# Kernel optimization log

Hardware: AMD Instinct MI355X
Metric: run time of the kernel (lower is better)

## Reference

```python
import functools
import jax, jax.numpy as jnp
from jax import lax

D_MODEL = 1024
BATCH = 2
SEQ = 16384
DEPTH = 4
DEC_BATCH = 16
DEC_SEQ = 32
PAST_LEN = 2048

CHUNK = 64
Q_BLOCK = 128
MIX_WIDTH = D_MODEL
SB_WIDTH = MIX_WIDTH // 2
RET_WIDTH = MIX_WIDTH - SB_WIDTH
SB_HEAD_DIM = 64
SB_HEADS = SB_WIDTH // SB_HEAD_DIM
RET_HEAD_DIM = 128
RET_HEADS = RET_WIDTH // RET_HEAD_DIM
IN_SPLITS = (SB_WIDTH, 2 * SB_WIDTH, 3 * SB_WIDTH, 3 * SB_WIDTH + RET_WIDTH,
             3 * SB_WIDTH + 2 * RET_WIDTH, 3 * SB_WIDTH + 3 * RET_WIDTH)
IN_WIDTH = 3 * SB_WIDTH + 4 * RET_WIDTH
D_FF = ((8 * D_MODEL + 3 * 256 - 1) // (3 * 256)) * 256
N_MOD = 6
ROPE_BASE = 10000.0
EPS = 1e-6


def rms_norm(x, g):
    xf = x.astype(jnp.float32)
    y = xf * lax.rsqrt(jnp.mean(xf * xf, axis=-1, keepdims=True) + EPS)
    return (y * g.astype(jnp.float32)).astype(x.dtype)


def rotary(x, pos):
    half = x.shape[-1] // 2
    inv = ROPE_BASE ** (-jnp.arange(half, dtype=jnp.float32) / half)
    ang = pos.astype(jnp.float32)[:, None] * inv[None, :]
    cos, sin = jnp.cos(ang)[:, None, :], jnp.sin(ang)[:, None, :]
    xf = x.astype(jnp.float32)
    x1, x2 = xf[..., :half], xf[..., half:]
    return jnp.concatenate([x1 * cos - x2 * sin, x1 * sin + x2 * cos], axis=-1).astype(x.dtype)


def retention_log_decay():
    return jnp.log1p(-jnp.exp2(-5.0 - jnp.arange(RET_HEADS, dtype=jnp.float32)))


def modulation(c, w_ada, b_ada):
    mod = jax.nn.silu(c) @ w_ada + b_ada
    return tuple(m[:, None, :] for m in jnp.split(mod, N_MOD, axis=-1))


def project_heads(h, w_in, pos):
    B, T, _ = h.shape
    q_sb, k_sb, v_sb, q_r, k_r, v_r, gate = jnp.split(h @ w_in, IN_SPLITS, axis=-1)
    q_sb = q_sb.reshape(B, T, SB_HEADS, SB_HEAD_DIM)
    k_sb = k_sb.reshape(B, T, SB_HEADS, SB_HEAD_DIM)
    v_sb = v_sb.reshape(B, T, SB_HEADS, SB_HEAD_DIM)
    q_r = rotary(q_r.reshape(B, T, RET_HEADS, RET_HEAD_DIM), pos)
    k_r = rotary(k_r.reshape(B, T, RET_HEADS, RET_HEAD_DIM), pos) * (RET_HEAD_DIM ** -0.5)
    v_r = v_r.reshape(B, T, RET_HEADS, RET_HEAD_DIM)
    return q_sb, k_sb, v_sb, q_r, k_r, v_r, gate


def stick_breaking_weights(z, mask, cum):
    log_1m = jnp.where(mask, jax.nn.log_sigmoid(-z), 0.0)
    between = lax.cumsum(log_1m, axis=3, reverse=True) - log_1m + cum[..., None]
    w = jnp.where(mask, jnp.exp(jax.nn.log_sigmoid(z) + between), 0.0)
    return w, jnp.sum(log_1m, axis=3)


def stick_breaking_prompt(q, k, v):
    B, S, H, d = q.shape
    scale = d ** -0.5
    local = jnp.arange(Q_BLOCK)
    diag_mask = local[None, :] < local[:, None]

    def query_block(i):
        qi = lax.dynamic_slice_in_dim(q, i * Q_BLOCK, Q_BLOCK, axis=1)

        def cond(carry):
            return carry[0] >= 0

        def body(carry):
            j, acc, cum = carry
            kj = lax.dynamic_slice_in_dim(k, j * Q_BLOCK, Q_BLOCK, axis=1)
            vj = lax.dynamic_slice_in_dim(v, j * Q_BLOCK, Q_BLOCK, axis=1)
            z = jnp.einsum('bqhd,bkhd->bhqk', qi, kj, preferred_element_type=jnp.float32) * scale
            mask = jnp.logical_or(j < i, diag_mask)
            w, block_sum = stick_breaking_weights(z, mask, cum)
            acc = acc + jnp.einsum('bhqk,bkhd->bqhd', w, vj.astype(jnp.float32))
            return j - 1, acc, cum + block_sum

        init = (i, jnp.zeros((B, Q_BLOCK, H, d), jnp.float32),
                jnp.zeros((B, H, Q_BLOCK), jnp.float32))
        _, acc, _ = lax.while_loop(cond, body, init)
        return acc.astype(q.dtype)

    blocks = lax.map(query_block, jnp.arange(S // Q_BLOCK, dtype=jnp.int32))
    return blocks.transpose(1, 0, 2, 3, 4).reshape(B, S, H, d)


def stick_breaking_dense(q, k, v, q_pos, k_pos):
    z = jnp.einsum('bqhd,bkhd->bhqk', q, k, preferred_element_type=jnp.float32) * (q.shape[-1] ** -0.5)
    mask = k_pos[None, :] < q_pos[:, None]
    w, _ = stick_breaking_weights(z, mask, jnp.zeros(z.shape[:3], jnp.float32))
    return jnp.einsum('bhqk,bkhd->bqhd', w, v.astype(jnp.float32)).astype(q.dtype)


def retention_chunk(q, k, v, state, log_gamma):
    L = q.shape[1]
    q, k, v = (a.astype(jnp.float32) for a in (q, k, v))
    idx = jnp.arange(L, dtype=jnp.float32)
    diff = idx[:, None] - idx[None, :]
    decay = jnp.where(diff >= 0, jnp.exp(jnp.maximum(diff, 0.0)[None] * log_gamma[:, None, None]), 0.0)
    scores = jnp.einsum('blhd,bmhd->bhlm', q, k) * decay[None]
    inner = jnp.einsum('bhlm,bmhe->blhe', scores, v)
    q_decay = jnp.exp((idx + 1.0)[:, None] * log_gamma[None, :])
    cross = jnp.einsum('blhd,bhde->blhe', q, state) * q_decay[None, :, :, None]
    k_decay = jnp.exp((L - 1.0 - idx)[:, None] * log_gamma[None, :])
    new_state = (jnp.exp(L * log_gamma)[None, :, None, None] * state
                 + jnp.einsum('blhd,blhe->bhde', k * k_decay[None, :, :, None], v))
    return inner + cross, new_state


def retention_prompt(q, k, v):
    B, S, H, dk = q.shape
    dv = v.shape[-1]
    n_chunks = S // CHUNK
    log_gamma = retention_log_decay()

    def chunks(a):
        return a.reshape(B, n_chunks, CHUNK, H, a.shape[-1]).swapaxes(0, 1)

    def body(state, xs):
        o, state = retention_chunk(xs[0], xs[1], xs[2], state, log_gamma)
        return state, o

    state, o = lax.scan(body, jnp.zeros((B, H, dk, dv), jnp.float32), (chunks(q), chunks(k), chunks(v)))
    return o.swapaxes(0, 1).reshape(B, S, H, dv), state


def core_prompt(q_sb, k_sb, v_sb, q_r, k_r, v_r):
    o_sb = stick_breaking_prompt(q_sb, k_sb, v_sb)
    o_r, st = retention_prompt(q_r, k_r, v_r)
    return o_sb, o_r.astype(q_sb.dtype), (k_sb, v_sb, st.astype(q_sb.dtype))


def core_sample(cache_k, cache_v, state, q_sb, k_sb, v_sb, q_r, k_r, v_r):
    T = q_sb.shape[1]
    past = cache_k.shape[1]
    k_all = jnp.concatenate([cache_k.astype(k_sb.dtype), k_sb], axis=1)
    v_all = jnp.concatenate([cache_v.astype(v_sb.dtype), v_sb], axis=1)
    q_pos = past + jnp.arange(T)
    k_pos = jnp.arange(past + T)
    o_sb = stick_breaking_dense(q_sb, k_all, v_all, q_pos, k_pos)
    o_r, st = retention_chunk(q_r, k_r, v_r, state.astype(jnp.float32), retention_log_decay())
    return o_sb, o_r.astype(q_sb.dtype), (k_sb, v_sb, st.astype(q_sb.dtype))


def merge_heads(o_sb, o_ret, gate, g_sb, g_ret, w_out):
    B, T = o_sb.shape[:2]
    o_sb = rms_norm(o_sb.reshape(B, T, SB_WIDTH), g_sb)
    o_ret = rms_norm(o_ret, g_ret).reshape(B, T, RET_WIDTH) * jax.nn.silu(gate)
    return jnp.concatenate([o_sb, o_ret], axis=-1) @ w_out


def swiglu(h, w_ff_in, w_ff_out):
    g, u = jnp.split(h @ w_ff_in, 2, axis=-1)
    return (jax.nn.silu(g) * u) @ w_ff_out


def trunk_layer(x, c, pos, core, g_mix, g_ffn, w_ada, b_ada, w_in, g_sb, g_ret, w_out, w_ff_in, w_ff_out):
    sh1, sc1, gt1, sh2, sc2, gt2 = modulation(c, w_ada, b_ada)
    h = rms_norm(x, g_mix) * (1 + sc1) + sh1
    q_sb, k_sb, v_sb, q_r, k_r, v_r, gate = project_heads(h, w_in, pos)
    o_sb, o_ret, new_state = core(q_sb, k_sb, v_sb, q_r, k_r, v_r)
    x = x + gt1 * merge_heads(o_sb, o_ret, gate, g_sb, g_ret, w_out)
    h = rms_norm(x, g_ffn) * (1 + sc2) + sh2
    x = x + gt2 * swiglu(h, w_ff_in, w_ff_out)
    return x, new_state


def setup_inputs(seed: int = 0) -> dict:
    key = jax.random.key(seed)
    ks = jax.random.split(key, 18)

    def nrm(k, shape, s=1.0):
        return s * jax.random.normal(k, shape, jnp.float32)

    return {
        'x_prompt': nrm(ks[0], (BATCH, SEQ, D_MODEL)),
        'x_sample': nrm(ks[1], (DEC_BATCH, DEC_SEQ, D_MODEL)),
        'cache_sb_k': nrm(ks[2], (DEPTH, DEC_BATCH, PAST_LEN, SB_HEADS, SB_HEAD_DIM)),
        'cache_sb_v': nrm(ks[3], (DEPTH, DEC_BATCH, PAST_LEN, SB_HEADS, SB_HEAD_DIM)),
        'state_ret': nrm(ks[4], (DEPTH, DEC_BATCH, RET_HEADS, RET_HEAD_DIM, RET_HEAD_DIM), 0.5),
        'c_prompt': nrm(ks[5], (BATCH, D_MODEL)),
        'c_sample': nrm(ks[6], (DEC_BATCH, D_MODEL)),
        'g_norm_mix': 1.0 + nrm(ks[7], (DEPTH, D_MODEL), 0.02),
        'g_norm_ffn': 1.0 + nrm(ks[8], (DEPTH, D_MODEL), 0.02),
        'w_ada': nrm(ks[9], (DEPTH, D_MODEL, N_MOD * D_MODEL), 0.5 * D_MODEL ** -0.5),
        'b_ada': nrm(ks[10], (DEPTH, N_MOD * D_MODEL), 0.02),
        'w_in': nrm(ks[11], (DEPTH, D_MODEL, IN_WIDTH), D_MODEL ** -0.5),
        'g_sb_out': 1.0 + nrm(ks[12], (DEPTH, SB_WIDTH), 0.02),
        'g_ret_out': 1.0 + nrm(ks[13], (DEPTH, RET_HEADS, RET_HEAD_DIM), 0.02),
        'w_out': nrm(ks[14], (DEPTH, MIX_WIDTH, D_MODEL), MIX_WIDTH ** -0.5),
        'w_ff_in': nrm(ks[15], (DEPTH, D_MODEL, 2 * D_FF), D_MODEL ** -0.5),
        'w_ff_out': nrm(ks[16], (DEPTH, D_FF, D_MODEL), D_FF ** -0.5),
        'g_final': 1.0 + nrm(ks[17], (D_MODEL,), 0.02),
    }


def reference(x_prompt, x_sample, cache_sb_k, cache_sb_v, state_ret, c_prompt, c_sample,
              g_norm_mix, g_norm_ffn, w_ada, b_ada, w_in, g_sb_out, g_ret_out, w_out,
              w_ff_in, w_ff_out, g_final):
    pos_p = jnp.arange(x_prompt.shape[1])
    pos_s = cache_sb_k.shape[2] + jnp.arange(x_sample.shape[1])
    xp, xs = x_prompt, x_sample
    kp, vp, rp, ksm, vsm, rsm = [], [], [], [], [], []
    for l in range(DEPTH):
        weights = (g_norm_mix[l], g_norm_ffn[l], w_ada[l], b_ada[l], w_in[l], g_sb_out[l],
                   g_ret_out[l], w_out[l], w_ff_in[l], w_ff_out[l])
        xp, (k_new, v_new, r_new) = trunk_layer(xp, c_prompt, pos_p, core_prompt, *weights)
        kp.append(k_new)
        vp.append(v_new)
        rp.append(r_new)
        core_s = functools.partial(core_sample, cache_sb_k[l], cache_sb_v[l], state_ret[l])
        xs, (k_new, v_new, r_new) = trunk_layer(xs, c_sample, pos_s, core_s, *weights)
        ksm.append(k_new)
        vsm.append(v_new)
        rsm.append(r_new)
    y_prompt = rms_norm(xp, g_final)
    y_sample = rms_norm(xs, g_final)
    return (y_prompt, y_sample, jnp.stack(kp), jnp.stack(vp), jnp.stack(rp),
            jnp.stack(ksm), jnp.stack(vsm), jnp.stack(rsm))
```

## Files before the change

kernel.hip:

```cpp
#include <hip/hip_runtime.h>
#include <hip/hip_cooperative_groups.h>
#include <cstdio>
#include <cstdint>
namespace cg = cooperative_groups;
namespace pg8 {
#define PG8_LAS __attribute__((address_space(3)))
typedef unsigned short bf16_t;
typedef short bf16x8 __attribute__((ext_vector_type(8)));
typedef float f32x4 __attribute__((ext_vector_type(4)));
typedef unsigned u32x4 __attribute__((ext_vector_type(4)));
constexpr int BM = 256, BK = 64, HALF = 128, HTB = HALF * BK * 2  , STAGE_BYTES = 8 * HTB, NXCD = 8, WGM = 8;

__host__ __device__ __forceinline__ int lds_byte(int r, int c) { const int st = (r >> 4) * 2 + (c >> 5), rr = r & 15, cc = c & 31, ob = rr * 64 + cc * 2; return st * 1024 + (ob ^ (((ob >> 9) & 1) << 5)); }
__host__ __device__ __forceinline__ void stage_rc(int b, int& R, int& C) { const int st = b / 1024, sb = b % 1024, swz = sb ^ (((sb >> 9) & 1) << 5); R = (st >> 1) * 16 + swz / 64; C = (st & 1) * 32 + (swz % 64) / 2; }
__host__ __device__ __forceinline__ int perm32(int rho) { const int n = rho >> 4, i = rho & 15; return 8 * (i >> 2) + 4 * n + (i & 3); }

struct Unit { int pm, pn; };
struct Gemm { const bf16_t* A; const bf16_t* Bt; int M, N, K; };

struct StaticOrder {
    int nM, nN, nwg, G, c;
    __host__ __device__ void init(int M, int N, int G_, int c_) { nM = M / BM; nN = N / BM; nwg = nM * nN; G = G_; c = c_; }
    __host__ __device__ bool next(int i, Unit& u) const {
        const long L = (long)i * G + c; if (L >= nwg) return false;
// ... 503 lines not shown
        if (!FINAL) { const float* mr = MOD + (size_t)batch_of(m) * NMOD;
#pragma unroll
            for (int j = 0; j < 4; ++j) { const int c = 4 * lane + 256 * j; sc[j] = *(const f32x4*)(mr + sc_off + c); sh[j] = *(const f32x4*)(mr + sh_off + c); } }
#pragma unroll
        for (int j = 0; j < 4; ++j) ss += (v[j].x * v[j].x + v[j].y * v[j].y) + (v[j].z * v[j].z + v[j].w * v[j].w);
        const float rstd = rsqrtf(wave_sum(ss) * (1.f / DM) + EPS);
        if (FINAL) {
            float* o = P.out + (size_t)m * DM;
#pragma unroll
            for (int j = 0; j < 4; ++j) *(f32x4*)(o + 4 * lane + 256 * j) = v[j] * rstd * g[j];
        } else {
#pragma unroll
            for (int j = 0; j < 4; ++j) { const int c = 4 * lane + 256 * j;
                const f32x4 hh = v[j] * rstd * g[j] * (1.f + sc[j]) + sh[j];
                u32x2 w; w.x = pk2(hh.x, hh.y); w.y = pk2(hh.z, hh.w);
                *(u32x2*)(H + (size_t)m * DM + c) = w; }
        }
    }
}

__device__ __forceinline__ void sb_unit(const Params& P, int l, int u, LAS unsigned char* lds, int tid, int lane, int wave) {
    const bf16_t* QKV = (const bf16_t*)(P.ws + WS_QKV);
    const int h = wave, l32 = lane & 31, hf = lane >> 5;
    const bool samp = u >= 1024;
    int qrow0, nsteps; const float* ck = nullptr; const float* cv = nullptr;
    if (!samp) { const int b = u >> 9, qb = u & 511; qrow0 = b * SEQ + qb * 32; nsteps = qb + 1; }
    else { const int bs = u - 1024; qrow0 = MP + bs * 32; nsteps = 65; ck = P.in[2] + (size_t)(l * DB + bs) * PAST * 512; cv = P.in[3] + (size_t)(l * DB + bs) * PAST * 512; }
    bf16x8 qf[4];
#pragma unroll
    for (int ks = 0; ks < 4; ++ks) qf[ks] = *(const bf16x8*)(QKV + (size_t)(qrow0 + l32) * INW + h * 64 + ks * 16 + hf * 8);
    f32x16 O0, O1;
#pragma unroll
    for (int r = 0; r < 16; ++r) { O0[r] = 0.f; O1[r] = 0.f; }
    float cum = 0.f;
    LAS unsigned char* vt = lds + 66048 + wave * 4608;
    auto issue = [&](int s, bf16x8 (&k)[4], bf16x8 (&v)[4]) {
        if (!samp || s == 0) {
            const int krow0 = samp ? qrow0 : qrow0 - s * 32;
#pragma unroll
            for (int ks = 0; ks < 4; ++ks) k[ks] = *(const bf16x8*)(QKV + (size_t)(krow0 + l32) * INW + 512 + h * 64 + ks * 16 + hf * 8);
#pragma unroll
            for (int it = 0; it < 4; ++it) { const int id = it * 64 + lane, key = id >> 3, ch = id & 7;
                v[it] = *(const bf16x8*)(QKV + (size_t)(krow0 + key) * INW + 1024 + h * 64 + ch * 8); }
        } else {
            const int kpos0 = (64 - s) * 32;
#pragma unroll
            for (int ks = 0; ks < 4; ++ks) { const float* p = ck + (size_t)(kpos0 + l32) * 512 + h * 64 + ks * 16 + hf * 8; k[ks] = pack8(*(const f32x4*)p, *(const f32x4*)(p + 4)); }
#pragma unroll
            for (int it = 0; it < 4; ++it) { const int id = it * 64 + lane, key = id >> 3, ch = id & 7;
                const float* p = cv + (size_t)(kpos0 + key) * 512 + h * 64 + ch * 8;
                v[it] = pack8(*(const f32x4*)p, *(const f32x4*)(p + 4)); }
        }
    };
    bf16x8 kf[4], vr[4];
    issue(0, kf, vr);
    for (int s = 0; s < nsteps; ++s) {
#pragma unroll
        for (int it = 0; it < 4; ++it) { const int id = it * 64 + lane, key = id >> 3, ch = id & 7; *(LAS bf16x8*)(vt + key * 144 + ch * 16) = vr[it]; }
        bf16x8 kn[4];
#pragma unroll
        for (int ks = 0; ks < 4; ++ks) kn[ks] = kf[ks];
        if (s + 1 < nsteps) issue(s + 1, kn, vr);
        asm volatile("s_waitcnt lgkmcnt(0)" ::: "memory"); __builtin_amdgcn_wave_barrier();
        f32x16 S;
#pragma unroll
        for (int r = 0; r < 16; ++r) S[r] = 0.f;
#pragma unroll
        for (int ks = 0; ks < 4; ++ks) S = MFMA32(kf[ks], qf[ks], S);
        float L[16], lb[16]; bool valid[16];
#pragma unroll
        for (int r = 0; r < 16; ++r) {
            const float z = S[r] * 0.18033688011112042f;
            const float sp = fmaxf(z, 0.f) + __builtin_amdgcn_logf(1.f + __builtin_amdgcn_exp2f(-fabsf(z)));
            const int key = (r >> 2) * 8 + hf * 4 + (r & 3);
            valid[r] = (s != 0) || (key < l32);
            L[r] = valid[r] ? -sp : 0.f; lb[r] = z - sp;
        }
        float T[4], Pp[4];
#pragma unroll
        for (int g = 0; g < 4; ++g) { T[g] = (L[4 * g] + L[4 * g + 1]) + (L[4 * g + 2] + L[4 * g + 3]); Pp[g] = __shfl_xor(T[g], 32); }
        float later[4]; float tot = 0.f;
#pragma unroll
        for (int g = 3; g >= 0; --g) { later[g] = tot; tot += T[g] + Pp[g]; }
        float w[16];
#pragma unroll
        for (int g = 0; g < 4; ++g) {
            const float s3 = cum + later[g] + (hf == 0 ? Pp[g] : 0.f);
            const float s2 = s3 + L[4 * g + 3], s1 = s2 + L[4 * g + 2], s0 = s1 + L[4 * g + 1];
            w[4 * g + 3] = valid[4 * g + 3] ? __builtin_amdgcn_exp2f(lb[4 * g + 3] + s3) : 0.f;
            w[4 * g + 2] = valid[4 * g + 2] ? __builtin_amdgcn_exp2f(lb[4 * g + 2] + s2) : 0.f;
            w[4 * g + 1] = valid[4 * g + 1] ? __builtin_amdgcn_exp2f(lb[4 * g + 1] + s1) : 0.f;
            w[4 * g + 0] = valid[4 * g + 0] ? __builtin_amdgcn_exp2f(lb[4 * g + 0] + s0) : 0.f;
        }
        cum += tot;
#pragma unroll
        for (int c = 0; c < 2; ++c) {
            u32x4 pw; pw.x = pk2(w[8 * c], w[8 * c + 1]); pw.y = pk2(w[8 * c + 2], w[8 * c + 3]); pw.z = pk2(w[8 * c + 4], w[8 * c + 5]); pw.w = pk2(w[8 * c + 6], w[8 * c + 7]);
            const bf16x8 pa = __builtin_bit_cast(bf16x8, pw);
#pragma unroll
            for (int dt = 0; dt < 2; ++dt) {
                bf16x8 vb;
#pragma unroll
                for (int i = 0; i < 8; ++i) { const int key = 16 * c + 8 * (i >> 2) + 4 * hf + (i & 3); vb[i] = *(const LAS short*)(vt + key * 144 + (l32 + 32 * dt) * 2); }
                if (dt == 0) O0 = MFMA32(pa, vb, O0); else O1 = MFMA32(pa, vb, O1);
            }
        }
        asm volatile("" ::: "memory");
        if (__all(cum < -150.f)) break;
#pragma unroll
        for (int ks = 0; ks < 4; ++ks) kf[ks] = kn[ks];
    }
    LAS float* oa = (LAS float*)lds;
#pragma unroll
    for (int r = 0; r < 16; ++r) { const int q = (r >> 2) * 8 + hf * 4 + (r & 3); oa[q * 516 + h * 64 + l32] = O0[r]; oa[q * 516 + h * 64 + 32 + l32] = O1[r]; }
    __syncthreads();
    bf16_t* Ob = (bf16_t*)(P.ws + WS_O);
    const float* gsb = P.in[12] + (size_t)l * 512;
    {
        f32x4 ra[4], rb[4]; float sq[4];
#pragma unroll
        for (int rr = 0; rr < 4; ++rr) { const int q = wave * 4 + rr;
            ra[rr] = *(const LAS f32x4*)(oa + q * 516 + 4 * lane); rb[rr] = *(const LAS f32x4*)(oa + q * 516 + 256 + 4 * lane);
            const f32x4 a = ra[rr], b = rb[rr];
            sq[rr] = (a.x * a.x + a.y * a.y) + (a.z * a.z + a.w * a.w) + (b.x * b.x + b.y * b.y) + (b.z * b.z + b.w * b.w); }
#pragma unroll
        for (int o = 1; o < 64; o <<= 1) {
#pragma unroll
            for (int rr = 0; rr < 4; ++rr) sq[rr] += __shfl_xor(sq[rr], o);
        }
        const f32x4 ga = *(const f32x4*)(gsb + 4 * lane), gb = *(const f32x4*)(gsb + 256 + 4 * lane);
#pragma unroll
        for (int rr = 0; rr < 4; ++rr) { const int q = wave * 4 + rr;
            const float rstd = rsqrtf(sq[rr] * (1.f / 512.f) + EPS);
            const f32x4 ya = ra[rr] * rstd * ga, yb = rb[rr] * rstd * gb;
            u32x2 wa, wb; wa.x = pk2(ya.x, ya.y); wa.y = pk2(ya.z, ya.w); wb.x = pk2(yb.x, yb.y); wb.y = pk2(yb.z, yb.w);
            *(u32x2*)(Ob + (size_t)(qrow0 + q) * DM + 4 * lane) = wa; *(u32x2*)(Ob + (size_t)(qrow0 + q) * DM + 256 + 4 * lane) = wb; }
    }
    __syncthreads();
}

__device__ __forceinline__ void ret_unit(const Params& P, int l, LAS unsigned char* lds, int tid, int lane, int wave,
                                         int row0, int pos0, int nchunks, int L, int h, const float* init, float* outst, bool state_only) {
    const bf16_t* QKV = (const bf16_t*)(P.ws + WS_QKV); bf16_t* Ob = (bf16_t*)(P.ws + WS_O);
    const f32x2* ROPE = (const f32x2*)(P.ws + WS_ROPE);
    const float lg2 = log2f(1.f - exp2f(-5.f - (float)h));
    LAS unsigned char *Qn = lds, *Kn = lds + 17408, *KdT = lds + 34816, *VT = lds + 53248, *SbT = lds + 71680, *Pm = lds + 106496;
    LAS float* of = (LAS float*)lds;
    const int l32 = lane & 31, hf = lane >> 5;
    const int sdt = wave >> 1, set0 = (wave & 1) * 2;
    f32x16 S0, S1;
#pragma unroll
    for (int r = 0; r < 16; ++r) { S0[r] = 0.f; S1[r] = 0.f; }
    if (init) {
        const float* ip = init + (sdt * 32 + hf * 4) * 128 + set0 * 32 + l32;
#pragma unroll
        for (int r = 0; r < 16; ++r) { S0[r] = ip[((r >> 2) * 8 + (r & 3)) * 128]; S1[r] = ip[((r >> 2) * 8 + (r & 3)) * 128 + 32]; if ((r & 3) == 3) asm volatile("" ::: "memory"); }
    }
    if (!state_only) {
#pragma unroll
        for (int g = 0; g < 4; ++g) { const int d0 = sdt * 32 + g * 8 + hf * 4;
            u32x2 a, b; a.x = pk2(S0[4 * g], S0[4 * g + 1]); a.y = pk2(S0[4 * g + 2], S0[4 * g + 3]); b.x = pk2(S1[4 * g], S1[4 * g + 1]); b.y = pk2(S1[4 * g + 2], S1[4 * g + 3]);
            *(LAS u32x2*)(SbT + (set0 * 32 + l32) * 272 + d0 * 2) = a; *(LAS u32x2*)(SbT + ((set0 + 1) * 32 + l32) * 272 + d0 * 2) = b; }
    }
    const float gL = exp2f((float)L * lg2);
    const int lt = wave >> 2, et = wave & 3;
    bf16x8 rk1, rk2, rq1, rq2, rv0, rv1; f32x4 rcs[4];
    const bf16x8 z8 = {0, 0, 0, 0, 0, 0, 0, 0};
    auto issue = [&](int c) {
        const int t = tid >> 3, i0 = (tid & 7) * 8; const bool ok = t < L;
        const size_t row = (size_t)(row0 + c * 64 + t);
        rk1 = z8; rk2 = z8; rq1 = z8; rq2 = z8;
#pragma unroll
        for (int i = 0; i < 4; ++i) rcs[i] = (f32x4){0.f, 0.f, 0.f, 0.f};
        if (ok) {
            rk1 = *(const bf16x8*)(QKV + row * INW + 2048 + h * 128 + i0); rk2 = *(const bf16x8*)(QKV + row * INW + 2048 + h * 128 + 64 + i0);
            if (!state_only) { rq1 = *(const bf16x8*)(QKV + row * INW + 1536 + h * 128 + i0); rq2 = *(const bf16x8*)(QKV + row * INW + 1536 + h * 128 + 64 + i0); }
            const f32x4* rp = (const f32x4*)(ROPE + (size_t)(pos0 + c * 64 + t) * 64 + i0);
#pragma unroll
            for (int i = 0; i < 4; ++i) rcs[i] = rp[i];
        }
        const int t0 = tid >> 4, ch = tid & 15;
        rv0 = z8; rv1 = z8;
        if (t0 < L) rv0 = *(const bf16x8*)(QKV + (size_t)(row0 + c * 64 + t0) * INW + 2560 + h * 128 + ch * 8);
        if (t0 + 32 < L) rv1 = *(const bf16x8*)(QKV + (size_t)(row0 + c * 64 + t0 + 32) * INW + 2560 + h * 128 + ch * 8);
    };
    issue(0);
    const int l32_0 = l32, hf_0 = hf, tid_0 = tid; const float lg2_0 = lg2;
#pragma unroll 1
    for (int c = 0; c < nchunks; ++c) {
        int l32 = l32_0, hf = hf_0, tid = tid_0; float lg2 = lg2_0;
        asm volatile("" : "+v"(l32), "+v"(hf), "+v"(tid), "+v"(lg2));
        {
            const int t = tid >> 3, pc = tid & 7, i0 = pc * 8; const bool ok = t < L;
            const float kd = ok ? __builtin_amdgcn_exp2f((float)(L - 1 - t) * lg2) : 0.f;
            const int tsw = (((t >> 3) ^ pc) << 4) + (t & 7) * 2;
            float cs_c[8], cs_s[8];
#pragma unroll
            for (int i = 0; i < 4; ++i) { cs_c[2 * i] = rcs[i].x; cs_s[2 * i] = rcs[i].y; cs_c[2 * i + 1] = rcs[i].z; cs_s[2 * i + 1] = rcs[i].w; }
            {
                float o1[8], o2[8];
#pragma unroll
                for (int i = 0; i < 8; ++i) { const float x1 = bf2f((unsigned short)rk1[i]), x2 = bf2f((unsigned short)rk2[i]);
                    o1[i] = (x1 * cs_c[i] - x2 * cs_s[i]) * 0.08838834764831845f; o2[i] = (x1 * cs_s[i] + x2 * cs_c[i]) * 0.08838834764831845f; }
                if (!state_only) {
                    u32x4 a, b; a.x = pk2(o1[0], o1[1]); a.y = pk2(o1[2], o1[3]); a.z = pk2(o1[4], o1[5]); a.w = pk2(o1[6], o1[7]);
                    b.x = pk2(o2[0], o2[1]); b.y = pk2(o2[2], o2[3]); b.z = pk2(o2[4], o2[5]); b.w = pk2(o2[6], o2[7]);
                    *(LAS u32x4*)(Kn + t * 272 + i0 * 2) = a; *(LAS u32x4*)(Kn + t * 272 + (64 + i0) * 2) = b;
                }
#pragma unroll
                for (int i = 0; i < 8; ++i) { *(LAS unsigned short*)(KdT + (i0 + i) * 144 + tsw) = (unsigned short)f2bf(o1[i] * kd); *(LAS unsigned short*)(KdT + (64 + i0 + i) * 144 + tsw) = (unsigned short)f2bf(o2[i] * kd); }
            }
            if (!state_only) {
                float o1[8], o2[8];
#pragma unroll
                for (int i = 0; i < 8; ++i) { const float x1 = bf2f((unsigned short)rq1[i]), x2 = bf2f((unsigned short)rq2[i]);
                    o1[i] = x1 * cs_c[i] - x2 * cs_s[i]; o2[i] = x1 * cs_s[i] + x2 * cs_c[i]; }
                u32x4 a, b; a.x = pk2(o1[0], o1[1]); a.y = pk2(o1[2], o1[3]); a.z = pk2(o1[4], o1[5]); a.w = pk2(o1[6], o1[7]);
                b.x = pk2(o2[0], o2[1]); b.y = pk2(o2[2], o2[3]); b.z = pk2(o2[4], o2[5]); b.w = pk2(o2[6], o2[7]);
                *(LAS u32x4*)(Qn + t * 272 + i0 * 2) = a; *(LAS u32x4*)(Qn + t * 272 + (64 + i0) * 2) = b;
            }
            {
                const int t0 = tid >> 4, ch = tid & 15, sw = ch & 7;
                const int o0 = (((t0 >> 3) ^ sw) << 4) + (t0 & 7) * 2, o1b = ((((t0 + 32) >> 3) ^ sw) << 4) + (t0 & 7) * 2;
#pragma unroll
                for (int i = 0; i < 8; ++i) { *(LAS short*)(VT + (ch * 8 + i) * 144 + o0) = rv0[i]; *(LAS short*)(VT + (ch * 8 + i) * 144 + o1b) = rv1[i]; }
            }
        }
        if (c + 1 < nchunks) issue(c + 1);
        unsigned gpre[8];
#pragma unroll
        for (int rr = 0; rr < 8; ++rr) { const int t = wave * 8 + rr; gpre[rr] = (!state_only && t < L) ? *(const unsigned*)(QKV + (size_t)(row0 + c * 64 + t) * INW + 3072 + h * 128 + lane * 2) : 0u; }
        __syncthreads();
        f32x16 acc;
        if (!state_only) {
#pragma unroll
            for (int r = 0; r < 16; ++r) acc[r] = 0.f;
#pragma unroll
            for (int ks = 0; ks < 8; ++ks) { const bf16x8 a = *(const LAS bf16x8*)(Qn + (lt * 32 + l32) * 272 + (ks * 16 + hf * 8) * 2), b = *(const LAS bf16x8*)(SbT + (et * 32 + l32) * 272 + (ks * 16 + hf * 8) * 2); acc = MFMA32(a, b, acc); }
#pragma unroll
            for (int r = 0; r < 16; ++r) { const int tl = lt * 32 + (r >> 2) * 8 + hf * 4 + (r & 3); acc[r] *= __builtin_amdgcn_exp2f((float)(tl + 1) * lg2); }
            if (wave < 4) {
                const int slt = wave >> 1, smt = wave & 1;
                f32x16 sc;
#pragma unroll
                for (int r = 0; r < 16; ++r) sc[r] = 0.f;
                if (slt >= smt) {
#pragma unroll
                    for (int ks = 0; ks < 8; ++ks) { const bf16x8 a = *(const LAS bf16x8*)(Qn + (slt * 32 + l32) * 272 + (ks * 16 + hf * 8) * 2), b = *(const LAS bf16x8*)(Kn + (smt * 32 + l32) * 272 + (ks * 16 + hf * 8) * 2); sc = MFMA32(a, b, sc); }
                }
                const int tm = smt * 32 + l32;
#pragma unroll
                for (int r = 0; r < 16; ++r) { const int tl = slt * 32 + (r >> 2) * 8 + hf * 4 + (r & 3);
                    const float p = tl >= tm ? sc[r] * __builtin_amdgcn_exp2f((float)(tl - tm) * lg2) : 0.f;
                    *(LAS unsigned short*)(Pm + tl * 144 + tm * 2) = (unsigned short)f2bf(p); }
            }
            __syncthreads();
#pragma unroll
            for (int ms = 0; ms < 4; ++ms) { const bf16x8 a = *(const LAS bf16x8*)(Pm + (lt * 32 + l32) * 144 + (ms * 16 + hf * 8) * 2), b = *(const LAS bf16x8*)(VT + (et * 32 + l32) * 144 + (((ms * 2 + hf) ^ ((et * 4 + (l32 >> 3)) & 7)) << 4)); acc = MFMA32(a, b, acc); }
#pragma unroll
            for (int r = 0; r < 16; ++r) { const int tl = lt * 32 + (r >> 2) * 8 + hf * 4 + (r & 3); of[tl * 132 + et * 32 + l32] = acc[r]; }
        }
#pragma unroll
        for (int r = 0; r < 16; ++r) { S0[r] *= gL; S1[r] *= gL; }
#pragma unroll
        for (int ts = 0; ts < 4; ++ts) {
            const int cc = ts * 2 + hf, rs = l32 >> 3;
            const bf16x8 a = *(const LAS bf16x8*)(KdT + (sdt * 32 + l32) * 144 + ((cc ^ ((sdt * 4 + rs) & 7)) << 4));
            const bf16x8 b0 = *(const LAS bf16x8*)(VT + (set0 * 32 + l32) * 144 + ((cc ^ ((set0 * 4 + rs) & 7)) << 4)), b1 = *(const LAS bf16x8*)(VT + ((set0 + 1) * 32 + l32) * 144 + ((cc ^ (((set0 + 1) * 4 + rs) & 7)) << 4));
            S0 = MFMA32(a, b0, S0); S1 = MFMA32(a, b1, S1);
        }
        if (!state_only) {
#pragma unroll
            for (int g = 0; g < 4; ++g) { const int d0 = sdt * 32 + g * 8 + hf * 4;
                u32x2 a, b; a.x = pk2(S0[4 * g], S0[4 * g + 1]); a.y = pk2(S0[4 * g + 2], S0[4 * g + 3]); b.x = pk2(S1[4 * g], S1[4 * g + 1]); b.y = pk2(S1[4 * g + 2], S1[4 * g + 3]);
                *(LAS u32x2*)(SbT + (set0 * 32 + l32) * 272 + d0 * 2) = a; *(LAS u32x2*)(SbT + ((set0 + 1) * 32 + l32) * 272 + d0 * 2) = b; }
            __syncthreads();
            const f32x2 gr = *(const f32x2*)(P.in[13] + (size_t)(l * 4 + h) * 128 + lane * 2);
            f32x2 ov[8]; float sq[8];
#pragma unroll
            for (int rr = 0; rr < 8; ++rr) { ov[rr] = *(const LAS f32x2*)(of + (wave * 8 + rr) * 132 + lane * 2); sq[rr] = ov[rr].x * ov[rr].x + ov[rr].y * ov[rr].y; }
#pragma unroll
            for (int o = 1; o < 64; o <<= 1) {
#pragma unroll
                for (int rr = 0; rr < 8; ++rr) sq[rr] += __shfl_xor(sq[rr], o);
            }
#pragma unroll
            for (int rr = 0; rr < 8; ++rr) {
                const int t = wave * 8 + rr;
                if (t < L) {
                    const float rstd = rsqrtf(sq[rr] * (1.f / 128.f) + EPS);
                    const size_t row = (size_t)(row0 + c * 64 + t);
                    const unsigned gg = gpre[rr];
                    const float y0 = ov[rr].x * rstd * gr.x * silu_f(bf2f(gg & 0xffffu)), y1 = ov[rr].y * rstd * gr.y * silu_f(bf2f(gg >> 16));
                    *(unsigned*)(Ob + row * DM + 512 + h * 128 + lane * 2) = pk2(y0, y1);
                }
            }
        }
        __syncthreads();
    }
    if (outst) {
        float* op = outst + (sdt * 32 + hf * 4) * 128 + set0 * 32 + l32;
#pragma unroll
        for (int r = 0; r < 16; ++r) { op[((r >> 2) * 8 + (r & 3)) * 128] = S0[r]; op[((r >> 2) * 8 + (r & 3)) * 128 + 32] = S1[r]; if ((r & 3) == 3) asm volatile("" ::: "memory"); }
    }
}


#define XB_TMO      128
#define XB_XCNT(j)  (256  + 64 * (j))
#define XB_XSUB(j)  (1280 + 64 * (j))
#define XB_XGEN(j)  (2304 + 64 * (j))
#define XB_TOP      3328
#define XB_TOPGEN   3392
#define XCD_BAR_WORDS 3456
#define XB_SPIN_CAP (1u << 18)

__device__ __forceinline__ unsigned xb_ld(unsigned* p)              { return __hip_atomic_load(p, __ATOMIC_RELAXED, __HIP_MEMORY_SCOPE_AGENT); }
__device__ __forceinline__ unsigned xb_add(unsigned* p, unsigned v) { return __hip_atomic_fetch_add(p, v, __ATOMIC_RELAXED, __HIP_MEMORY_SCOPE_AGENT); }
__device__ __forceinline__ unsigned xb_xcc_id() { return (unsigned)__builtin_amdgcn_s_getreg((3 << 11) | 20) & 0xFu; }
#define XB_SPIN(cond, bar) do { unsigned _sp = 0; while (cond) { __builtin_amdgcn_s_sleep(1); \
    if ((++_sp & 255u) == 0u) { if (xb_ld(&(bar)[XB_TMO])) break; if (_sp > XB_SPIN_CAP) { atomicAdd(&(bar)[XB_TMO], 1u); break; } } } } while (0)

struct XcdBarrier {
    unsigned* bar; unsigned x;
    volatile LAS unsigned* st;
};

__device__ __forceinline__ XcdBarrier xcd_barrier_post(unsigned* bar, volatile LAS unsigned* st) {
    XcdBarrier b; b.bar = bar; b.x = xb_xcc_id(); b.st = st;
    if (threadIdx.x == 0) (void)xb_add(&bar[XB_XCNT(b.x)], 1u);
    return b;
}
__device__ __forceinline__ void xcd_barrier_complete(unsigned* bar, unsigned x, unsigned& nloc, unsigned& nx) {
    const unsigned G = gridDim.x * gridDim.y * gridDim.z;
    unsigned sum, cnt, mine, sp = 0u;
    for (;;) {
        sum = 0u; cnt = 0u; mine = 0u;
#pragma unroll
        for (unsigned j = 0; j < 16; ++j) { const unsigned c = xb_ld(&bar[XB_XCNT(j)]); sum += c; cnt += (c > 0u) ? 1u : 0u; mine = (j == x) ? c : mine; }
        if (sum == G) break;
        __builtin_amdgcn_s_sleep(1);
        if ((++sp & 255u) == 0u) { if (xb_ld(&bar[XB_TMO])) break; if (sp > XB_SPIN_CAP) { atomicAdd(&bar[XB_TMO], 1u); break; } }
    }
    nloc = mine > 0u ? mine : 1u; nx = cnt > 0u ? cnt : 1u;
}

__device__ __forceinline__ void xcd_barrier(const XcdBarrier& b) {
    asm volatile("s_waitcnt vmcnt(0)" ::: "memory");
    __syncthreads();
    if (threadIdx.x == 0) {
        unsigned* bar = b.bar;
        __builtin_amdgcn_s_waitcnt(0);
        unsigned nloc = b.st[0], nx = b.st[1];
        if (nloc == 0u) { xcd_barrier_complete(bar, b.x, nloc, nx); b.st[0] = nloc; b.st[1] = nx; }
        const unsigned old = xb_add(&bar[XB_XSUB(b.x)], 1u);
        const unsigned gen = old / nloc;
        if (old + 1u == (gen + 1u) * nloc) {
            __builtin_amdgcn_fence(__ATOMIC_RELEASE, "agent");
            asm volatile("s_waitcnt vmcnt(0)" ::: "memory");
            const unsigned og = xb_add(&bar[XB_TOP], 1u);
            const unsigned tg = og / nx;
            if (og + 1u == (tg + 1u) * nx) xb_add(&bar[XB_TOPGEN], 1u);
            else XB_SPIN(xb_ld(&bar[XB_TOPGEN]) == tg, bar);
            __builtin_amdgcn_fence(__ATOMIC_ACQUIRE, "agent");
            xb_add(&bar[XB_XGEN(b.x)], 1u);
            asm volatile("s_waitcnt vmcnt(0)" ::: "memory");
        } else {
            XB_SPIN(xb_ld(&bar[XB_XGEN(b.x)]) == gen, bar);
            __builtin_amdgcn_fence(__ATOMIC_ACQUIRE, "agent");
            asm volatile("s_waitcnt vmcnt(0)" ::: "memory");
        }
    }
    __syncthreads();
}
__global__ void __launch_bounds__(512, 2) fwd_megakernel(Params P) {
    extern __shared__ __attribute__((aligned(16))) unsigned char lds_raw[];
    LAS unsigned char* lds = (LAS unsigned char*)lds_raw;
    cg::grid_group grid = cg::this_grid();
    int tid = threadIdx.x, lane = tid & 63, wave = __builtin_amdgcn_readfirstlane(tid >> 6);
#define REFRESH() do { tid = threadIdx.x; asm volatile("" : "+v"(tid)); lane = tid & 63; wave = __builtin_amdgcn_readfirstlane(tid >> 6); } while (0)
    const int G = gridDim.x, bx = blockIdx.x;
    bf16_t* H = (bf16_t*)(P.ws + WS_H); bf16_t* Ob = (bf16_t*)(P.ws + WS_O); bf16_t* QKV = (bf16_t*)(P.ws + WS_QKV); bf16_t* ACT = QKV;
    bf16_t* X = (bf16_t*)(P.ws + WS_X); float* U = (float*)(P.ws + WS_U);
    const float* MOD = (const float*)(P.ws + WS_MOD);

    volatile LAS unsigned* bst = (volatile LAS unsigned*)(lds + LDS_BYTES - 64);
    if (tid == 0) { bst[0] = 0u; bst[1] = 0u; }
    __syncthreads();
    const XcdBarrier xbar = xcd_barrier_post((unsigned*)(P.ws + WS_BAR), bst);
#ifndef SK_P0
    p0_phase(P, lds, tid, lane, wave);
#endif
    xcd_barrier(xbar); REFRESH();
    {
        const f32x4* part = (const f32x4*)(P.ws + WS_PART); f32x4* mod4 = (f32x4*)(P.ws + WS_MOD);
        constexpr int NV = DEPTH * NBI * NMOD / 4;
        for (int i = bx * 512 + tid; i < NV; i += G * 512) {
            f32x4 a = part[i];
#pragma unroll
            for (int kc = 1; kc < 8; ++kc) a += part[(size_t)kc * NV + i];
            mod4[i] = a;
        }
    }
    if (P.ws == nullptr) grid.sync();
    xcd_barrier(xbar); REFRESH();
#pragma unroll 1
    for (int l = 0; l < DEPTH; ++l) {
        norm_phase<false>(P, l, l == 0, P.in[7] + (size_t)l * DM, 0, 1024, lane, wave);
        xcd_barrier(xbar); REFRESH();
#ifndef SK_G1
        {
            pg8::Gemm g{H, (const bf16_t*)(P.ws + WS_WIN) + (size_t)l * INW * DM, MP, INW, DM}; pg8::StaticOrder S; S.init(MP, INW, G, bx);
            EpiQKV E{QKV, P.out, l};
            pg8::gemm_phase<EpiQKV, pg8::StaticOrder, true, true>(lds, g, S, E);
            SEpiQKV SE{QKV, P.out, l};
            sgemm_st_phase<SEpiQKV>(lds, H + (size_t)MP * DM, DM, g.Bt, DM, INW / 64, tid, lane, wave, SE);
        }
#endif
        xcd_barrier(xbar); REFRESH();
        {
            unsigned* qhead = (unsigned*)(P.ws + WS_CTR) + l * 64;
            volatile LAS unsigned* qslot = (volatile LAS unsigned*)(lds + LDS_BYTES - 128);
            for (;;) {
                if (tid == 0) *qslot = __hip_atomic_fetch_add(qhead, 1u, __ATOMIC_RELAXED, __HIP_MEMORY_SCOPE_AGENT);
                __syncthreads();
                const int u = (int)*qslot;
                __syncthreads();
                if (u >= 1360) break;
                if (u < 256) { const int bh = u >> 5, seg = u & 31, b = bh >> 2, h = bh & 3;
                    ret_unit(P, l, lds, tid, lane, wave, b * SEQ + seg * 512, seg * 512, 8, 64, h, nullptr, U + (size_t)(bh * 32 + seg) * 16384, true);
                    asm volatile("s_waitcnt vmcnt(0)" ::: "memory");
                    __syncthreads();
                    if (tid == 0) {
                        __builtin_amdgcn_fence(__ATOMIC_RELEASE, "agent");
                        asm volatile("s_waitcnt vmcnt(0)" ::: "memory");
                        const unsigned old = __hip_atomic_fetch_add((unsigned*)(P.ws + WS_CTR + 1024) + l * 8 + bh, 1u, __ATOMIC_RELAXED, __HIP_MEMORY_SCOPE_AGENT);
                        const unsigned last = (old == 31u) ? 1u : 0u;
                        if (last) { __builtin_amdgcn_fence(__ATOMIC_ACQUIRE, "agent"); asm volatile("s_waitcnt vmcnt(0)" ::: "memory"); }
                        qslot[1] = last;
                    }
                    __syncthreads();
                    if (qslot[1]) {
                        const float g512 = exp2f(512.f * log2f(1.f - exp2f(-5.f - (float)h)));
#pragma unroll 1
                        for (int j = 0; j < 32; ++j) {
                            const int within = j * 512 + tid;
                            float* up = U + (size_t)bh * 32 * 16384 + within; float sst = 0.f;
                            float uv[32];
#pragma unroll
                            for (int sg = 0; sg < 32; ++sg) uv[sg] = up[(size_t)sg * 16384];
#pragma unroll
                            for (int sg = 0; sg < 32; ++sg) { up[(size_t)sg * 16384] = sst; sst = g512 * sst + uv[sg]; }
                            P.out[OFF_RP + ((size_t)l * 8 + bh) * 16384 + within] = sst;
                        }
                    }
                }
                else if (u < 272) sb_unit(P, l, 1024 + (u - 256), lds, tid, lane, wave);
                else if (u < 1296) { const int v = u - 272; sb_unit(P, l, (v & 1) * 512 + (511 - (v >> 1)), lds, tid, lane, wave); }
                else { const int idx = u - 1296, bs = idx >> 2, h = idx & 3; const size_t so = ((size_t)(l * DB + bs) * 4 + h) * 16384;
                    ret_unit(P, l, lds, tid, lane, wave, MP + bs * 32, PAST, 1, 32, h, P.in[4] + so, P.out + OFF_RS + so, false); }
            }
        }
        xcd_barrier(xbar); REFRESH();
#ifndef SK_R3
        for (int u = bx; u < 256; u += G) { const int bh = u >> 5, seg = u & 31, b = bh >> 2, h = bh & 3;
            ret_unit(P, l, lds, tid, lane, wave, b * SEQ + seg * 512, seg * 512, 8, 64, h, U + (size_t)(bh * 32 + seg) * 16384, nullptr, false); }
#endif
        xcd_barrier(xbar); REFRESH();
#ifndef SK_G2
        {
            pg8::Gemm g{Ob, (const bf16_t*)(P.ws + WS_WOUT) + (size_t)l * DM * DM, MP, DM, DM}; pg8::StaticOrder S; S.init(MP, DM, G, bx);
            EpiResid E{l == 0 ? P.in[0] : nullptr, l == 0 ? P.in[1] : nullptr, X, MOD + (size_t)l * NBI * NMOD + 2048};
            pg8::gemm_phase<EpiResid, pg8::StaticOrder, true, true>(lds, g, S, E);
            SEpiResid SE{l == 0 ? P.in[1] : nullptr, X + (size_t)MP * DM, MOD + (size_t)l * NBI * NMOD + 2048};
            sgemm_phase<8, 8, SEpiResid>(lds, Ob + (size_t)MP * DM, DM, g.Bt, DM, DM / 64, tid, lane, wave, SE);
        }
#endif
        xcd_barrier(xbar); REFRESH();
        norm_phase<false>(P, l, false, P.in[8] + (size_t)l * DM, 3072, 4096, lane, wave);
        xcd_barrier(xbar); REFRESH();
#ifndef SK_G3
        {
            pg8::Gemm g{H, (const bf16_t*)(P.ws + WS_WFI) + (size_t)l * 2 * DFF * DM, MP, 2 * DFF, DM}; pg8::StaticOrder S; S.init(MP, 2 * DFF, G, bx);
            EpiSwiGLU E{ACT};
            pg8::gemm_phase<EpiSwiGLU, pg8::StaticOrder, true, true>(lds, g, S, E);
            SEpiSwiGLU SE{ACT};
            sgemm_st_phase<SEpiSwiGLU>(lds, H + (size_t)MP * DM, DM, g.Bt, DM, (2 * DFF / 256) * 4, tid, lane, wave, SE);
        }
#endif
        xcd_barrier(xbar); REFRESH();
#ifndef SK_G4
        {
            pg8::Gemm g{ACT, (const bf16_t*)(P.ws + WS_WFO) + (size_t)l * DM * DFF, MP, DM, DFF}; pg8::StaticOrder S; S.init(MP, DM, G, bx);
            EpiResid E{nullptr, nullptr, X, MOD + (size_t)l * NBI * NMOD + 5120};
            pg8::gemm_phase<EpiResid, pg8::StaticOrder, true, true>(lds, g, S, E);
            SEpiResid SE{nullptr, X + (size_t)MP * DM, MOD + (size_t)l * NBI * NMOD + 5120};
            sgemm_phase<22, 11, SEpiResid>(lds, ACT + (size_t)MP * DFF, DFF, g.Bt, DFF, DM / 64, tid, lane, wave, SE);
        }
#endif
        xcd_barrier(xbar); REFRESH();
    }
    norm_phase<true>(P, 0, false, P.in[17], 0, 0, lane, wave);
}

extern "C" void kernel_launch(void* const* d_in, const int* in_sizes, int n_in, void* d_out, int out_size, void* d_ws, size_t ws_size, hipStream_t stream) {
    static int grid = 0;
    if (grid == 0) {
        if (n_in != 18 || ws_size < WS_END) { fprintf(stderr, "kernel_launch: unexpected n_in %d / ws_size %zu\n", n_in, ws_size); grid = -1; return; }
        int dev = 0, cus = 0, per_cu = 0;
        (void)hipGetDevice(&dev); (void)hipDeviceGetAttribute(&cus, hipDeviceAttributeMultiprocessorCount, dev);
        if (hipFuncSetAttribute((const void*)fwd_megakernel, hipFuncAttributeMaxDynamicSharedMemorySize, LDS_BYTES) != hipSuccess) { fprintf(stderr, "kernel_launch: hipFuncSetAttribute failed\n"); grid = -1; return; }
        (void)hipOccupancyMaxActiveBlocksPerMultiprocessor(&per_cu, (const void*)fwd_megakernel, 512, LDS_BYTES);
        (void)hipGetLastError();
        if (per_cu < 1) { fprintf(stderr, "kernel_launch: occupancy query says %d blocks per CU\n", per_cu); per_cu = 1; }
        grid = cus;
    }
    if (grid < 0) return;
    (void)hipMemsetAsync((char*)d_ws + WS_BAR, 0, 20480, stream);
    Params p{};
    for (int i = 0; i < 18; ++i) p.in[i] = (const float*)d_in[i];
    p.out = (float*)d_out; p.ws = (unsigned char*)d_ws;
    void* args[] = {&p};
    hipError_t e = hipLaunchCooperativeKernel((const void*)fwd_megakernel, dim3(grid), dim3(512), args, LDS_BYTES, stream);
    if (e != hipSuccess) fprintf(stderr, "cooperative launch failed: %s (grid %d)\n", hipGetErrorString(e), grid);
}
```

Baseline: 4.932 ms.

## Fold retention output pass into work queue with per-head flags instead of grid barrier

The final retention chunk pass, which used to run after a grid-wide barrier, now joins the dynamic work queue as 256 extra units. Each unit spins on a per-(batch,head) flag that the state-scan unit sets once the inter-segment states are written. This removes one grid barrier per layer and lets retention output work overlap with stick-breaking units. Workspace pointers and the barrier handle are also recomputed through macros to reduce register pressure. The trade-off is the risk of spin-waiting if the flag producers are scheduled late.

```diff
diff --git a/kernel.hip b/kernel.hip
--- a/kernel.hip
+++ b/kernel.hip
@@ -679,7 +679,8 @@
 #pragma unroll
     for (int r = 0; r < 16; ++r) { S0[r] = 0.f; S1[r] = 0.f; }
     if (init) {
-        const float* ip = init + (sdt * 32 + hf * 4) * 128 + set0 * 32 + l32;
+        int ipo = (sdt * 32 + hf * 4) * 128 + set0 * 32 + l32; asm volatile("" : "+v"(ipo));
+        const float* ip = init + ipo;
 #pragma unroll
         for (int r = 0; r < 16; ++r) { S0[r] = ip[((r >> 2) * 8 + (r & 3)) * 128]; S1[r] = ip[((r >> 2) * 8 + (r & 3)) * 128 + 32]; if ((r & 3) == 3) asm volatile("" ::: "memory"); }
     }
@@ -907,18 +908,23 @@
     int tid = threadIdx.x, lane = tid & 63, wave = __builtin_amdgcn_readfirstlane(tid >> 6);
 #define REFRESH() do { tid = threadIdx.x; asm volatile("" : "+v"(tid)); lane = tid & 63; wave = __builtin_amdgcn_readfirstlane(tid >> 6); } while (0)
     const int G = gridDim.x, bx = blockIdx.x;
-    bf16_t* H = (bf16_t*)(P.ws + WS_H); bf16_t* Ob = (bf16_t*)(P.ws + WS_O); bf16_t* QKV = (bf16_t*)(P.ws + WS_QKV); bf16_t* ACT = QKV;
-    bf16_t* X = (bf16_t*)(P.ws + WS_X); float* U = (float*)(P.ws + WS_U);
-    const float* MOD = (const float*)(P.ws + WS_MOD);
+#define H ((bf16_t*)(P.ws + WS_H))
+#define Ob ((bf16_t*)(P.ws + WS_O))
+#define QKV ((bf16_t*)(P.ws + WS_QKV))
+#define ACT ((bf16_t*)(P.ws + WS_QKV))
+#define X ((bf16_t*)(P.ws + WS_X))
+#define U ((float*)(P.ws + WS_U))
+#define MOD ((const float*)(P.ws + WS_MOD))
 
     volatile LAS unsigned* bst = (volatile LAS unsigned*)(lds + LDS_BYTES - 64);
     if (tid == 0) { bst[0] = 0u; bst[1] = 0u; }
     __syncthreads();
-    const XcdBarrier xbar = xcd_barrier_post((unsigned*)(P.ws + WS_BAR), bst);
+    (void)xcd_barrier_post((unsigned*)(P.ws + WS_BAR), bst);
+#define XBAR() do { XcdBarrier xb_; xb_.bar = (unsigned*)(P.ws + WS_BAR); xb_.x = xb_xcc_id(); xb_.st = (volatile LAS unsigned*)(lds + LDS_BYTES - 64); xcd_barrier(xb_); } while (0)
 #ifndef SK_P0
     p0_phase(P, lds, tid, lane, wave);
 #endif
-    xcd_barrier(xbar); REFRESH();
+    XBAR(); REFRESH();
     {
         const f32x4* part = (const f32x4*)(P.ws + WS_PART); f32x4* mod4 = (f32x4*)(P.ws + WS_MOD);
         constexpr int NV = DEPTH * NBI * NMOD / 4;
@@ -930,11 +936,11 @@
         }
     }
     if (P.ws == nullptr) grid.sync();
-    xcd_barrier(xbar); REFRESH();
+    XBAR(); REFRESH();
 #pragma unroll 1
     for (int l = 0; l < DEPTH; ++l) {
         norm_phase<false>(P, l, l == 0, P.in[7] + (size_t)l * DM, 0, 1024, lane, wave);
-        xcd_barrier(xbar); REFRESH();
+        XBAR(); REFRESH();
 #ifndef SK_G1
         {
             pg8::Gemm g{H, (const bf16_t*)(P.ws + WS_WIN) + (size_t)l * INW * DM, MP, INW, DM}; pg8::StaticOrder S; S.init(MP, INW, G, bx);
@@ -944,7 +950,7 @@
             sgemm_st_phase<SEpiQKV>(lds, H + (size_t)MP * DM, DM, g.Bt, DM, INW / 64, tid, lane, wave, SE);
         }
 #endif
-        xcd_barrier(xbar); REFRESH();
+        XBAR(); REFRESH();
         {
             unsigned* qhead = (unsigned*)(P.ws + WS_CTR) + l * 64;
             volatile LAS unsigned* qslot = (volatile LAS unsigned*)(lds + LDS_BYTES - 128);
@@ -953,7 +959,8 @@
                 __syncthreads();
                 const int u = (int)*qslot;
                 __syncthreads();
-                if (u >= 1360) break;
+                if (u >= 1616) break;
+                REFRESH();
                 if (u < 256) { const int bh = u >> 5, seg = u & 31, b = bh >> 2, h = bh & 3;
                     ret_unit(P, l, lds, tid, lane, wave, b * SEQ + seg * 512, seg * 512, 8, 64, h, nullptr, U + (size_t)(bh * 32 + seg) * 16384, true);
                     asm volatile("s_waitcnt vmcnt(0)" ::: "memory");
@@ -980,20 +987,29 @@
                             for (int sg = 0; sg < 32; ++sg) { up[(size_t)sg * 16384] = sst; sst = g512 * sst + uv[sg]; }
                             P.out[OFF_RP + ((size_t)l * 8 + bh) * 16384 + within] = sst;
                         }
+                        asm volatile("s_waitcnt vmcnt(0)" ::: "memory");
+                        __syncthreads();
+                        if (tid == 0) { __builtin_amdgcn_fence(__ATOMIC_RELEASE, "agent"); asm volatile("s_waitcnt vmcnt(0)" ::: "memory");
+                            __hip_atomic_store((unsigned*)(P.ws + WS_CTR + 1152) + l * 8 + bh, 1u, __ATOMIC_RELAXED, __HIP_MEMORY_SCOPE_AGENT); }
                     }
                 }
                 else if (u < 272) sb_unit(P, l, 1024 + (u - 256), lds, tid, lane, wave);
                 else if (u < 1296) { const int v = u - 272; sb_unit(P, l, (v & 1) * 512 + (511 - (v >> 1)), lds, tid, lane, wave); }
-                else { const int idx = u - 1296, bs = idx >> 2, h = idx & 3; const size_t so = ((size_t)(l * DB + bs) * 4 + h) * 16384;
+                else if (u < 1360) { const int idx = u - 1296, bs = idx >> 2, h = idx & 3; const size_t so = ((size_t)(l * DB + bs) * 4 + h) * 16384;
                     ret_unit(P, l, lds, tid, lane, wave, MP + bs * 32, PAST, 1, 32, h, P.in[4] + so, P.out + OFF_RS + so, false); }
-            }
-        }
-        xcd_barrier(xbar); REFRESH();
-#ifndef SK_R3
-        for (int u = bx; u < 256; u += G) { const int bh = u >> 5, seg = u & 31, b = bh >> 2, h = bh & 3;
-            ret_unit(P, l, lds, tid, lane, wave, b * SEQ + seg * 512, seg * 512, 8, 64, h, U + (size_t)(bh * 32 + seg) * 16384, nullptr, false); }
-#endif
-        xcd_barrier(xbar); REFRESH();
+                else {
+                    const int v = u - 1360, bh = v >> 5, seg = v & 31, b = bh >> 2, h = bh & 3;
+                    if (tid == 0) {
+                        unsigned* fl = (unsigned*)(P.ws + WS_CTR + 1152) + l * 8 + bh; unsigned sp = 0u;
+                        while (__hip_atomic_load(fl, __ATOMIC_RELAXED, __HIP_MEMORY_SCOPE_AGENT) == 0u && ++sp < (1u << 22)) __builtin_amdgcn_s_sleep(2);
+                        __builtin_amdgcn_fence(__ATOMIC_ACQUIRE, "agent"); asm volatile("s_waitcnt vmcnt(0)" ::: "memory");
+                    }
+                    __syncthreads();
+                    ret_unit(P, l, lds, tid, lane, wave, b * SEQ + seg * 512, seg * 512, 8, 64, h, (const float*)(P.ws + WS_U) + (size_t)(bh * 32 + seg) * 16384, nullptr, false);
+                }
+            }
+        }
+        XBAR(); REFRESH();
 #ifndef SK_G2
         {
             pg8::Gemm g{Ob, (const bf16_t*)(P.ws + WS_WOUT) + (size_t)l * DM * DM, MP, DM, DM}; pg8::StaticOrder S; S.init(MP, DM, G, bx);
@@ -1003,9 +1019,9 @@
             sgemm_phase<8, 8, SEpiResid>(lds, Ob + (size_t)MP * DM, DM, g.Bt, DM, DM / 64, tid, lane, wave, SE);
         }
 #endif
-        xcd_barrier(xbar); REFRESH();
+        XBAR(); REFRESH();
         norm_phase<false>(P, l, false, P.in[8] + (size_t)l * DM, 3072, 4096, lane, wave);
-        xcd_barrier(xbar); REFRESH();
+        XBAR(); REFRESH();
 #ifndef SK_G3
         {
             pg8::Gemm g{H, (const bf16_t*)(P.ws + WS_WFI) + (size_t)l * 2 * DFF * DM, MP, 2 * DFF, DM}; pg8::StaticOrder S; S.init(MP, 2 * DFF, G, bx);
@@ -1015,7 +1031,7 @@
             sgemm_st_phase<SEpiSwiGLU>(lds, H + (size_t)MP * DM, DM, g.Bt, DM, (2 * DFF / 256) * 4, tid, lane, wave, SE);
         }
 #endif
-        xcd_barrier(xbar); REFRESH();
+        XBAR(); REFRESH();
 #ifndef SK_G4
         {
             pg8::Gemm g{ACT, (const bf16_t*)(P.ws + WS_WFO) + (size_t)l * DM * DFF, MP, DM, DFF}; pg8::StaticOrder S; S.init(MP, DM, G, bx);
@@ -1025,11 +1041,18 @@
             sgemm_phase<22, 11, SEpiResid>(lds, ACT + (size_t)MP * DFF, DFF, g.Bt, DFF, DM / 64, tid, lane, wave, SE);
         }
 #endif
-        xcd_barrier(xbar); REFRESH();
+        XBAR(); REFRESH();
     }
     norm_phase<true>(P, 0, false, P.in[17], 0, 0, lane, wave);
 }
 
+#undef H
+#undef Ob
+#undef QKV
+#undef ACT
+#undef X
+#undef U
+#undef MOD
 extern "C" void kernel_launch(void* const* d_in, const int* in_sizes, int n_in, void* d_out, int out_size, void* d_ws, size_t ws_size, hipStream_t stream) {
     static int grid = 0;
     if (grid == 0) {
```

Result: no change. 4.929 ms (-0.1%).
